# Performance work log

Measured on AMD Instinct MI355X. Metric: run time of the kernel, lower is better.

The kernel has to match this reference:

```python
"""Hybrid bidirectional encoder trunk (2 layers), applied with the same weights to two request batches.

Inputs:  x_prompt (BATCH, SEQ, D_MODEL), x_sample (DEC_BATCH, DEC_SEQ, D_MODEL), plus weights.
Outputs: (y_prompt (BATCH, SEQ, D_MODEL), y_sample (DEC_BATCH, DEC_SEQ, D_MODEL)).

Each layer: h += 1/2 SwiGLU(RMSNorm(h)); h += Mixer(RMSNorm(h)); h += 1/2 SwiGLU(RMSNorm(h)).
Even layers: Mixer = [A: dilated sliding-window attention (mixture of dilations, ALiBi) ||
                      B: GQA with per-head RMS-normed q/k and 2-D axial rotary positions],
             one combined input projection, outputs concatenated into one output projection.
Odd layers:  Mixer = C: windowed (+-128) GQA with a learned per-head sink logit and ALiBi.
Final RMSNorm.
"""
import jax, jax.numpy as jnp
from jax import lax
import numpy as np

D_MODEL = 1024
BATCH = 1
SEQ = 16384
DEPTH = 2
DEC_BATCH = 4
DEC_SEQ = 4096

HEAD_DIM = 64
GRID_W = 64
BLOCK = 128
D_FF = 2816
EPS = 1e-6
NEG = -1e30
A_HEADS = 8
A_BRANCHES = ((128, 1), (512, 4), (2048, 16))
B_Q_HEADS = 8
B_KV_HEADS = 2
ROPE_THETA = 10000.0
C_Q_HEADS = 16
C_KV_HEADS = 4
C_WINDOW = 128

N_EVEN = (DEPTH + 1) // 2
N_ODD = DEPTH // 2
A_W = A_HEADS * HEAD_DIM
BQ_W = B_Q_HEADS * HEAD_DIM
BKV_W = B_KV_HEADS * HEAD_DIM
AB_COLS = 3 * A_W + BQ_W + 2 * BKV_W
AB_OUT = A_W + BQ_W
CQ_W = C_Q_HEADS * HEAD_DIM
CKV_W = C_KV_HEADS * HEAD_DIM
C_COLS = CQ_W + 2 * CKV_W


def alibi_slopes(n):
    return jnp.asarray(2.0 ** (-8.0 * (np.arange(n) + 1) / n), dtype=jnp.float32)


def rmsnorm(x, g):
    xf = x.astype(jnp.float32)
    y = xf * lax.rsqrt(jnp.mean(xf * xf, axis=-1, keepdims=True) + EPS)
    return (y * g.astype(jnp.float32)).astype(x.dtype)


def swiglu(x, w1, w3, w2):
    return (jax.nn.silu(x @ w1) * (x @ w3)) @ w2


def dilated_attention(q, k, v, slopes):
    """q,k,v: (B,T,H,Dh). Each branch gathers keys at offsets d*j, |d*j| <= window/2.
    Branch outputs are combined weighted by their softmax denominators."""
    bsz, T, H, Dh = q.shape
    nb = T // BLOCK
    scale = Dh ** -0.5
    offsets = [np.arange(-(w // (2 * d)), w // (2 * d) + 1) * d for (w, d) in A_BRANCHES]
    qb = q.reshape(bsz, nb, BLOCK, H, Dh).swapaxes(0, 1)
    starts = jnp.arange(nb) * BLOCK

    def one_block(args):
        qblk, start = args
        qf = qblk.astype(jnp.float32) * scale
        qpos = start + jnp.arange(BLOCK)
        ms, ls, os_ = [], [], []
        for off in offsets:
            off_j = jnp.asarray(off, dtype=jnp.int32)
            idx = qpos[:, None] + off_j[None, :]
            valid = (idx >= 0) & (idx < T)
            idxc = jnp.clip(idx, 0, T - 1)
            kg = jnp.take(k, idxc, axis=1).astype(jnp.float32)
            vg = jnp.take(v, idxc, axis=1).astype(jnp.float32)
            s = jnp.einsum('bqhd,bqkhd->bhqk', qf, kg)
            s = s - slopes[:, None, None] * jnp.abs(off_j.astype(jnp.float32))[None, None, :]
            s = jnp.where(valid[None, None], s, NEG)
            m = jnp.max(s, axis=-1, keepdims=True)
            p = jnp.exp(s - m)
            l = jnp.sum(p, axis=-1, keepdims=True)
            o = jnp.einsum('bhqk,bqkhd->bhqd', p, vg) / l
            ms.append(m); ls.append(l); os_.append(o)
        m_all = jnp.stack(ms)
        wgt = jnp.exp(m_all - jnp.max(m_all, axis=0, keepdims=True)) * jnp.stack(ls)
        out = jnp.sum(wgt * jnp.stack(os_), axis=0) / jnp.sum(wgt, axis=0)
        return out.transpose(0, 2, 1, 3)

    out = lax.map(one_block, (qb, starts))
    return out.swapaxes(0, 1).reshape(bsz, T, H, Dh)


def axial_rope(T):
    rows = T // GRID_W
    row = jnp.repeat(jnp.arange(rows), GRID_W).astype(jnp.float32)
    col = jnp.tile(jnp.arange(GRID_W), rows).astype(jnp.float32)
    half = HEAD_DIM // 2
    freqs = ROPE_THETA ** (-jnp.arange(0, half, 2, dtype=jnp.float32) / half)
    ang = jnp.concatenate([row[:, None] * freqs, col[:, None] * freqs], axis=-1)
    return jnp.cos(ang)[:, None, :], jnp.sin(ang)[:, None, :]


def apply_rope(x, cos, sin):
    xf = x.astype(jnp.float32)
    x1, x2 = xf[..., 0::2], xf[..., 1::2]
    r = jnp.stack([x1 * cos - x2 * sin, x1 * sin + x2 * cos], axis=-1)
    return r.reshape(xf.shape)


def global_gqa(q, k, v):
    """q: (B,T,Hq,Dh) f32, k,v: (B,T,Hkv,Dh). Dense bidirectional, 128-query blocks."""
    bsz, T, Hq, Dh = q.shape
    Hkv = k.shape[2]
    G = Hq // Hkv
    nb = T // BLOCK
    scale = Dh ** -0.5
    kf = k.astype(jnp.float32)
    vf = v.astype(jnp.float32)
    qb = (q * scale).reshape(bsz, nb, BLOCK, Hkv, G, Dh).swapaxes(0, 1)

    def one_block(qblk):
        s = jnp.einsum('bqhgd,bkhd->bhgqk', qblk, kf)
        p = jax.nn.softmax(s, axis=-1)
        return jnp.einsum('bhgqk,bkhd->bqhgd', p, vf)

    out = lax.map(one_block, qb)
    return out.swapaxes(0, 1).reshape(bsz, T, Hq, Dh)


def banded_sink_gqa(q, k, v, sinks, slopes):
    """q: (B,T,Hq,Dh), k,v: (B,T,Hkv,Dh); |t-s| <= C_WINDOW, ALiBi, per-head sink logit."""
    bsz, T, Hq, Dh = q.shape
    Hkv = k.shape[2]
    G = Hq // Hkv
    nb = T // BLOCK
    scale = Dh ** -0.5
    qb = q.astype(jnp.float32).reshape(bsz, nb, BLOCK, Hkv, G, Dh) * scale

    def band(x):
        xp = jnp.pad(x.astype(jnp.float32), ((0, 0), (BLOCK, BLOCK), (0, 0), (0, 0)))
        xp = xp.reshape(bsz, nb + 2, BLOCK, Hkv, Dh)
        return jnp.concatenate([xp[:, :-2], xp[:, 1:-1], xp[:, 2:]], axis=2)

    kw, vw = band(k), band(v)
    rel = (jnp.arange(3 * BLOCK) - BLOCK)[None, :] - jnp.arange(BLOCK)[:, None]
    kpos = (jnp.arange(nb) * BLOCK)[:, None] + jnp.arange(3 * BLOCK)[None, :] - BLOCK
    valid = (jnp.abs(rel)[None] <= C_WINDOW) & ((kpos >= 0) & (kpos < T))[:, None, :]
    s = jnp.einsum('bnqhgd,bnkhd->bnhgqk', qb, kw)
    s = s - slopes.reshape(Hkv, G)[:, :, None, None] * jnp.abs(rel).astype(jnp.float32)
    s = jnp.where(valid[None, :, None, None], s, NEG)
    sk = sinks.astype(jnp.float32).reshape(Hkv, G)[:, :, None, None]
    m = jnp.maximum(jnp.max(s, axis=-1, keepdims=True), sk)
    p = jnp.exp(s - m)
    denom = jnp.sum(p, axis=-1, keepdims=True) + jnp.exp(sk - m)
    o = jnp.einsum('bnhgqk,bnkhd->bnqhgd', p / denom, vw)
    return o.reshape(bsz, T, Hq, Dh)


def mixer_ab(u, w_in, w_out, q_gain, k_gain):
    bsz, T, _ = u.shape
    proj = u @ w_in
    splits = list(np.cumsum([A_W, A_W, A_W, BQ_W, BKV_W]))
    aq, ak, av, bq, bk, bv = jnp.split(proj, splits, axis=-1)
    shp = lambda t, h: t.reshape(bsz, T, h, HEAD_DIM)
    a_out = dilated_attention(shp(aq, A_HEADS), shp(ak, A_HEADS), shp(av, A_HEADS), alibi_slopes(A_HEADS))
    cos, sin = axial_rope(T)
    bqh = apply_rope(rmsnorm(shp(bq, B_Q_HEADS), q_gain), cos, sin)
    bkh = apply_rope(rmsnorm(shp(bk, B_KV_HEADS), k_gain), cos, sin)
    b_out = global_gqa(bqh, bkh, shp(bv, B_KV_HEADS))
    cat = jnp.concatenate([a_out.reshape(bsz, T, A_W), b_out.reshape(bsz, T, BQ_W)], axis=-1).astype(u.dtype)
    return cat @ w_out


def mixer_c(u, w_in, w_out, sinks):
    bsz, T, _ = u.shape
    proj = u @ w_in
    cq, ck, cv = jnp.split(proj, [CQ_W, CQ_W + CKV_W], axis=-1)
    o = banded_sink_gqa(cq.reshape(bsz, T, C_Q_HEADS, HEAD_DIM), ck.reshape(bsz, T, C_KV_HEADS, HEAD_DIM),
                        cv.reshape(bsz, T, C_KV_HEADS, HEAD_DIM), sinks, alibi_slopes(C_Q_HEADS))
    return o.reshape(bsz, T, CQ_W).astype(u.dtype) @ w_out


def trunk(x, norm_g, ffn_w1, ffn_w3, ffn_w2, ab_w_in, ab_w_out, ab_q_gain, ab_k_gain,
          c_w_in, c_w_out, c_sink, final_g):
    h = x
    for layer in range(DEPTH):
        h = h + 0.5 * swiglu(rmsnorm(h, norm_g[layer, 0]), ffn_w1[layer, 0], ffn_w3[layer, 0], ffn_w2[layer, 0])
        u = rmsnorm(h, norm_g[layer, 1])
        i = layer // 2
        if layer % 2 == 0:
            h = h + mixer_ab(u, ab_w_in[i], ab_w_out[i], ab_q_gain[i], ab_k_gain[i])
        else:
            h = h + mixer_c(u, c_w_in[i], c_w_out[i], c_sink[i])
        h = h + 0.5 * swiglu(rmsnorm(h, norm_g[layer, 2]), ffn_w1[layer, 1], ffn_w3[layer, 1], ffn_w2[layer, 1])
    return rmsnorm(h, final_g)


def setup_inputs(seed: int = 0) -> dict:
    key = jax.random.key(seed)
    ks = jax.random.split(key, 16)
    f32 = jnp.float32
    nrm = lambda k, shape, fan_in: jax.random.normal(k, shape, f32) * (fan_in ** -0.5)
    return {
        "x_prompt": jax.random.normal(ks[0], (BATCH, SEQ, D_MODEL), f32),
        "x_sample": jax.random.normal(ks[1], (DEC_BATCH, DEC_SEQ, D_MODEL), f32),
        "norm_g": 1.0 + 0.01 * jax.random.normal(ks[2], (DEPTH, 3, D_MODEL), f32),
        "ffn_w1": nrm(ks[3], (DEPTH, 2, D_MODEL, D_FF), D_MODEL),
        "ffn_w3": nrm(ks[4], (DEPTH, 2, D_MODEL, D_FF), D_MODEL),
        "ffn_w2": nrm(ks[5], (DEPTH, 2, D_FF, D_MODEL), D_FF),
        "ab_w_in": nrm(ks[6], (N_EVEN, D_MODEL, AB_COLS), D_MODEL),
        "ab_w_out": nrm(ks[7], (N_EVEN, AB_OUT, D_MODEL), AB_OUT),
        "ab_q_gain": 1.0 + 0.01 * jax.random.normal(ks[8], (N_EVEN, HEAD_DIM), f32),
        "ab_k_gain": 1.0 + 0.01 * jax.random.normal(ks[9], (N_EVEN, HEAD_DIM), f32),
        "c_w_in": nrm(ks[10], (N_ODD, D_MODEL, C_COLS), D_MODEL),
        "c_w_out": nrm(ks[11], (N_ODD, CQ_W, D_MODEL), CQ_W),
        "c_sink": jax.random.normal(ks[12], (N_ODD, C_Q_HEADS), f32),
        "final_g": 1.0 + 0.01 * jax.random.normal(ks[13], (D_MODEL,), f32),
    }


def reference(x_prompt, x_sample, norm_g, ffn_w1, ffn_w3, ffn_w2, ab_w_in, ab_w_out, ab_q_gain, ab_k_gain,
              c_w_in, c_w_out, c_sink, final_g):
    y_prompt = trunk(x_prompt, norm_g, ffn_w1, ffn_w3, ffn_w2, ab_w_in, ab_w_out, ab_q_gain, ab_k_gain,
                     c_w_in, c_w_out, c_sink, final_g)
    y_sample = trunk(x_sample, norm_g, ffn_w1, ffn_w3, ffn_w2, ab_w_in, ab_w_out, ab_q_gain, ab_k_gain,
                     c_w_in, c_w_out, c_sink, final_g)
    return (y_prompt, y_sample)
```

## Files before the change

### kernel.hip

```cpp
#include <hip/hip_runtime.h>
#include <hip/hip_cooperative_groups.h>
#include <cstdio>
namespace cg = cooperative_groups;

typedef unsigned short bf16_t;
typedef short bf16x8 __attribute__((ext_vector_type(8)));
typedef float f32x16 __attribute__((ext_vector_type(16)));
#define DI __device__ __forceinline__
#define OPAQUE_TID(v) int v = threadIdx.x; asm volatile("" : "+v"(v))
#define MFMA32(a, b, c) __builtin_amdgcn_mfma_f32_32x32x16_bf16((a), (b), (c), 0, 0, 0)

constexpr int NTOK = 32768, DM = 1024, DFF = 2816;
constexpr int PROMPT_T = 16384, SAMPLE_T = 4096;
constexpr float EPS = 1e-6f;
constexpr float LOG2E = 1.4426950408889634f;

constexpr size_t W_UPA = 0, W_DNA = 5767168, W_UPB = 8650752, W_DNB = 14417920, W_IN = 17301504, W_OUT = 19660800, W_TOTAL = 20709376;

struct Params {
  const float* x_prompt; const float* x_sample; const float* norm_g; const float* w1; const float* w3; const float* w2;
  const float* ab_w_in; const float* ab_w_out; const float* ab_qg; const float* ab_kg;
  const float* c_w_in; const float* c_w_out; const float* c_sink; const float* final_g;
  float* h; bf16_t* wts; bf16_t* xn; bf16_t* big; unsigned* bar; float* ssq; bf16_t* h16;
  int ffn_chunks; int pad;
// ... 188 lines not shown
  const unsigned ldsw = (unsigned)wid * 1024u;
  const int aoff = lds_byte(wr * 64 + fr, fq * 8), boff = lds_byte(wc * 32 + fr, fq * 8);
#define PG8_SA(b, h) (((b) * 2 + (h)) * HTB)
#define PG8_SB(b, h) ((4 + (b) * 2 + (h)) * HTB)
#define PG8_STAGE(bufoff, gbase, voff) do { _Pragma("unroll") for (int _i = 0; _i < 2; ++_i) \
    __builtin_amdgcn_global_load_lds((const unsigned*)((const char*)(gbase) + (voff)[_i]), (PG8_LAS unsigned*)(lds + (bufoff) + ldsw + _i * 8192), 16, 0, 0); } while (0)
#define PG8_LDA(dst, b, h) do { _Pragma("unroll") for (int m = 0; m < 4; ++m) _Pragma("unroll") for (int k = 0; k < 2; ++k) dst[m][k] = *(const PG8_LAS bf16x8*)(lds + PG8_SA(b, h) + aoff + m * 2048 + k * 1024); } while (0)
#define PG8_LDB(dst, b, h) do { _Pragma("unroll") for (int n = 0; n < 2; ++n) _Pragma("unroll") for (int k = 0; k < 2; ++k) dst[n][k] = *(const PG8_LAS bf16x8*)(lds + PG8_SB(b, h) + boff + n * 2048 + k * 1024); } while (0)
#define PG8_MMA(ai, bj, At, Bt) do { __builtin_amdgcn_s_setprio(1); _Pragma("unroll") for (int m = 0; m < 4; ++m) _Pragma("unroll") for (int n = 0; n < 2; ++n) _Pragma("unroll") for (int k = 0; k < 2; ++k) \
    acc[ai][bj][m][n] = __builtin_amdgcn_mfma_f32_16x16x32_bf16(Bt[n][k], At[m][k], acc[ai][bj][m][n], 0, 0, 0); __builtin_amdgcn_s_setprio(0); } while (0)
#define PG8_WAIT_V(n) asm volatile("s_waitcnt vmcnt(" #n ")" ::: "memory")
#define PG8_WAIT_L(n) asm volatile("s_waitcnt lgkmcnt(" #n ")" ::: "memory")
#define PG8_BAR __builtin_amdgcn_s_barrier()
#define PG8_SCHED __builtin_amdgcn_sched_barrier(0)
  Unit cur, nxt; int ui = 0;
  if (!S.next(0, cur)) return;
  f32x4 acc[2][2][4][2];
  E.init(acc, cur, wr, wc, fr, fq);
#define PG8_RTAB(unit, buf) do { if constexpr (Epi::NEEDS_R) { const int rr_ = tid >> 1, hf_ = tid & 1; \
    const float4* sp_ = (const float4*)(E.ssq + (size_t)((unit).pm * BM + rr_) * 16 + hf_ * 8); const float4 a_ = sp_[0], b_ = sp_[1]; \
    float ss_ = a_.x + a_.y + a_.z + a_.w + b_.x + b_.y + b_.z + b_.w; ss_ += __shfl_xor(ss_, 1); \
    if (!hf_) ((PG8_LAS float*)(lds + RT_OFF))[(buf) * 256 + rr_] = rsqrtf(ss_ * (1.0f / DM) + EPS); } } while (0)
  PG8_RTAB(cur, 0);
  bf16x8 At[4][2], B0[2][2], B1[2][2];
  const char* cA = (const char*)gA + (size_t)cur.pm * tstep; const char* cB = (const char*)gBt + (size_t)cur.pn * tstep;
  PG8_STAGE(PG8_SB(0, 0), cB, voffB); PG8_STAGE(PG8_SA(0, 0), cA, voffA); PG8_STAGE(PG8_SB(0, 1), cB + hstep, voffB); PG8_STAGE(PG8_SA(0, 1), cA + hstep, voffA);
  if (wr == 1) PG8_BAR;
  PG8_WAIT_V(4); PG8_BAR;
  PG8_STAGE(PG8_SB(1, 0), cB + kstep, voffB); PG8_STAGE(PG8_SA(1, 0), cA + kstep, voffA); PG8_STAGE(PG8_SB(1, 1), cB + hstep + kstep, voffB);
  PG8_WAIT_V(6); PG8_BAR;
  for (;;) {
    const bool has_next = S.next(ui + 1, nxt);
    const char* nA = has_next ? (const char*)gA + (size_t)nxt.pm * tstep : cA; const char* nB = has_next ? (const char*)gBt + (size_t)nxt.pn * tstep : cB;
    for (int t = 0; t < nt; t += 2) {
      const bool last = (t == nt - 2);
      const char* a1 = cA + (size_t)(t + 1) * kstep;
      const char* a2 = last ? nA : cA + (size_t)(t + 2) * kstep; const char* b2 = last ? nB : cB + (size_t)(t + 2) * kstep;
      const char* a3 = a2 + kstep; const char* b3 = b2 + kstep;
      PG8_LDB(B0, 0, 0); PG8_SCHED; PG8_LDA(At, 0, 0); PG8_STAGE(PG8_SA(1, 1), a1 + hstep, voffA);
      PG8_WAIT_L(8); PG8_BAR; PG8_WAIT_L(0); PG8_MMA(0, 0, At, B0); PG8_BAR; PG8_SCHED;
      PG8_LDB(B1, 0, 1); PG8_STAGE(PG8_SB(0, 0), b2, voffB);
      PG8_BAR; PG8_WAIT_L(0); PG8_MMA(0, 1, At, B1); PG8_BAR;
      PG8_LDA(At, 0, 1); PG8_STAGE(PG8_SA(0, 0), a2, voffA);
      PG8_BAR; PG8_WAIT_L(0); PG8_MMA(1, 0, At, B0); PG8_BAR; PG8_SCHED;
      PG8_STAGE(PG8_SB(0, 1), b2 + hstep, voffB);
      PG8_WAIT_V(6); PG8_BAR; PG8_MMA(1, 1, At, B1); PG8_BAR;
      PG8_LDB(B0, 1, 0); PG8_SCHED; PG8_LDA(At, 1, 0); PG8_STAGE(PG8_SA(0, 1), a2 + hstep, voffA);
      PG8_WAIT_L(8); PG8_BAR; PG8_WAIT_L(0); PG8_MMA(0, 0, At, B0); PG8_BAR; PG8_SCHED;
      PG8_LDB(B1, 1, 1); PG8_STAGE(PG8_SB(1, 0), b3, voffB);
      PG8_BAR; PG8_WAIT_L(0); PG8_MMA(0, 1, At, B1); PG8_BAR;
      PG8_LDA(At, 1, 1); PG8_STAGE(PG8_SA(1, 0), a3, voffA);
      PG8_BAR; PG8_WAIT_L(0); PG8_MMA(1, 0, At, B0); PG8_BAR; PG8_SCHED;
      PG8_STAGE(PG8_SB(1, 1), b3 + hstep, voffB);
      PG8_WAIT_V(6); PG8_BAR; PG8_MMA(1, 1, At, B1); PG8_BAR;
    }
    E(acc, cur, wr, wc, fr, fq, (const PG8_LAS float*)(lds + RT_OFF) + (ui & 1) * 256);
    if (!has_next) break;
    E.init(acc, nxt, wr, wc, fr, fq);
    PG8_RTAB(nxt, (ui + 1) & 1);
    cur = nxt; cA = nA; cB = nB; ++ui;
  }
  PG8_WAIT_V(0);
  if (wr == 0) PG8_BAR;
  PG8_BAR;
#undef PG8_RTAB
#undef PG8_SA
#undef PG8_SB
#undef PG8_STAGE
#undef PG8_LDA
#undef PG8_LDB
#undef PG8_MMA
#undef PG8_WAIT_V
#undef PG8_WAIT_L
#undef PG8_BAR
#undef PG8_SCHED
}

DI void bprep_phase(const Params& p) {
  OPAQUE_TID(tid);
  const int pi = tid & 31, tl = tid >> 5;
  const float fr = exp2f(-(float)((pi & 15) * 2) * (1.0f / 32.0f) * 13.287712379549449f);
  const float qg0 = p.ab_qg[2 * pi], qg1 = p.ab_qg[2 * pi + 1], kg0 = p.ab_kg[2 * pi], kg1 = p.ab_kg[2 * pi + 1];
  for (int t = blockIdx.x * 16 + tl; t < NTOK; t += gridDim.x * 16) {
    const int pos = (t < PROMPT_T) ? t : ((t - PROMPT_T) & (SAMPLE_T - 1));
    const float ang = (float)((pi < 16) ? (pos >> 6) : (pos & 63)) * fr;
    const float cs = __cosf(ang), sn = __sinf(ang);
    unsigned* rowp = (unsigned*)(p.big + (size_t)t * 2304);
#pragma unroll
    for (int hd = 0; hd < 10; ++hd) {
      const int col = (hd < 8) ? (1536 + hd * 64) : (2048 + (hd - 8) * 64);
      unsigned u = rowp[(col >> 1) + pi];
      float x1 = bflo(u), x2 = bfhi(u);
      float ss = x1 * x1 + x2 * x2;
#pragma unroll
      for (int o = 16; o > 0; o >>= 1) ss += __shfl_xor(ss, o);
      const float r = rsqrtf(ss * (1.0f / 64.0f) + EPS);
      x1 = x1 * r * ((hd < 8) ? qg0 : kg0); x2 = x2 * r * ((hd < 8) ? qg1 : kg1);
      rowp[(col >> 1) + pi] = pack2(x1 * cs - x2 * sn, x1 * sn + x2 * cs);
    }
  }
}

template <int MODE>
DI void naive_attn(const Params& p, const bf16_t* __restrict__ proj, int ld, int qoff, int koff, int voff, int nqh, int G, bf16_t* cat, int cat_off) {
  const int total = NTOK * nqh;
  for (int idx = blockIdx.x * 256 + threadIdx.x; idx < total; idx += gridDim.x * 256) {
    const int head = idx / NTOK, t = idx % NTOK, hk = head / G;
    const int seq_base = (t < PROMPT_T) ? 0 : (PROMPT_T + ((t - PROMPT_T) / SAMPLE_T) * SAMPLE_T);
    const int T = (t < PROMPT_T) ? PROMPT_T : SAMPLE_T;
    const int pos = t - seq_base;
    float q[64], o[64];
    { const uint4* qp = (const uint4*)(proj + (size_t)t * ld + qoff + head * 64);
#pragma unroll
      for (int c = 0; c < 8; ++c) { uint4 v = qp[c]; q[8*c] = bflo(v.x); q[8*c+1] = bfhi(v.x); q[8*c+2] = bflo(v.y); q[8*c+3] = bfhi(v.y); q[8*c+4] = bflo(v.z); q[8*c+5] = bfhi(v.z); q[8*c+6] = bflo(v.w); q[8*c+7] = bfhi(v.w); } }
#pragma unroll
    for (int d = 0; d < 64; ++d) o[d] = 0.f;
    float m = -1e30f, l = 0.f, slope = 0.f;
    if (MODE == 0) slope = exp2f(-(float)(head + 1));
    if (MODE == 2) { slope = exp2f(-0.5f * (float)(head + 1)); m = p.c_sink[head]; l = 1.f; }
    const int nkeys = (MODE == 0) ? 387 : (MODE == 1 ? T : 257);
    for (int j = 0; j < nkeys; ++j) {
      int off;
      if (MODE == 0) { const int br = j / 129, jj = j % 129 - 64; off = jj * (br == 0 ? 1 : (br == 1 ? 4 : 16)); }
      else if (MODE == 1) off = j - pos;
      else off = j - 128;
      const int kp = pos + off;
      if (kp < 0 || kp >= T) continue;
      const uint4* kptr = (const uint4*)(proj + (size_t)(seq_base + kp) * ld + koff + hk * 64);
      float s = 0.f;
#pragma unroll
      for (int c = 0; c < 8; ++c) { uint4 v = kptr[c];
        s += q[8*c] * bflo(v.x) + q[8*c+1] * bfhi(v.x) + q[8*c+2] * bflo(v.y) + q[8*c+3] * bfhi(v.y) + q[8*c+4] * bflo(v.z) + q[8*c+5] * bfhi(v.z) + q[8*c+6] * bflo(v.w) + q[8*c+7] * bfhi(v.w); }
      s *= 0.125f;
      if (MODE != 1) s -= slope * fabsf((float)off);
      const float mn = fmaxf(m, s); const float al = __expf(m - mn), pw = __expf(s - mn);
      m = mn; l = l * al + pw;
      const uint4* vptr = (const uint4*)(proj + (size_t)(seq_base + kp) * ld + voff + hk * 64);
#pragma unroll
      for (int c = 0; c < 8; ++c) { uint4 v = vptr[c];
        o[8*c] = o[8*c] * al + pw * bflo(v.x); o[8*c+1] = o[8*c+1] * al + pw * bfhi(v.x); o[8*c+2] = o[8*c+2] * al + pw * bflo(v.y); o[8*c+3] = o[8*c+3] * al + pw * bfhi(v.y);
        o[8*c+4] = o[8*c+4] * al + pw * bflo(v.z); o[8*c+5] = o[8*c+5] * al + pw * bfhi(v.z); o[8*c+6] = o[8*c+6] * al + pw * bflo(v.w); o[8*c+7] = o[8*c+7] * al + pw * bfhi(v.w); }
    }
    const float inv = 1.f / l;
    uint4* op = (uint4*)(cat + (size_t)t * DM + cat_off + head * 64);
#pragma unroll
    for (int c = 0; c < 8; ++c) { uint4 v; v.x = pack2(o[8*c] * inv, o[8*c+1] * inv); v.y = pack2(o[8*c+2] * inv, o[8*c+3] * inv); v.z = pack2(o[8*c+4] * inv, o[8*c+5] * inv); v.w = pack2(o[8*c+6] * inv, o[8*c+7] * inv); op[c] = v; }
  }
}

typedef short s16x4 __attribute__((ext_vector_type(4)));
typedef __attribute__((address_space(3))) s16x4* lds_s16x4_ptr;
DI s16x4 vtr(const char* p) { return __builtin_amdgcn_ds_read_tr16_b64_v4i16((lds_s16x4_ptr)p); }

template <int MODE, int NQ>
DI void attn_unit(const bf16_t* __restrict__ proj, int ld, int seq_base, int kt0, int kt1, int koff, int voff,
                  int q0w, int qoff, int ooff, float slope2, float sink2, bf16_t* __restrict__ cat, char* lds) {
  OPAQUE_TID(tid);
  const int lane = tid & 63, wave = tid >> 6, r32 = lane & 31, hh = lane >> 5;
  constexpr float C2 = 0.125f * LOG2E;
  constexpr int NS = 6;
  bf16x8 qf[NQ][4];
#pragma unroll
  for (int nq = 0; nq < NQ; ++nq) { const bf16_t* qp = proj + (size_t)(seq_base + q0w + 32 * nq + r32) * ld + qoff + hh * 8;
#pragma unroll
    for (int ks = 0; ks < 4; ++ks) qf[nq][ks] = *(const bf16x8*)(qp + ks * 16); }
  f32x16 o[NQ][2];
  float m2[NQ], l[NQ];
#pragma unroll
  for (int nq = 0; nq < NQ; ++nq) { m2[nq] = (MODE == 2) ? sink2 : -1e30f; l[nq] = 0.f;
#pragma unroll
    for (int r = 0; r < 16; ++r) { o[nq][0][r] = 0.f; o[nq][1][r] = 0.f; } }
  PG8_LAS unsigned char* L = (PG8_LAS unsigned char*)lds;
  const bf16_t* kg = proj + (size_t)(seq_base + lane) * ld + koff + wave * 8;
  const bf16_t* vg = proj + (size_t)(seq_base + (wave & 3) * 16 + (lane >> 2)) * ld + voff + ((wave >> 2) * 4 + (lane & 3)) * 8;
  const unsigned sdst = (unsigned)__builtin_amdgcn_readfirstlane(wave * 1024);
#define ATT_ISSUE(tile, slot) do { const size_t go_ = (size_t)(tile) * 64 * ld; \
    __builtin_amdgcn_global_load_lds((const unsigned*)(kg + go_), (PG8_LAS unsigned*)(L + (slot) * 16384 + sdst), 16, 0, 0); \
    __builtin_amdgcn_global_load_lds((const unsigned*)(vg + go_), (PG8_LAS unsigned*)(L + (slot) * 16384 + 8192 + sdst), 16, 0, 0); } while (0)
  const int ktl = kt1 - 1;
  constexpr int TAB_OFF = 6 * 16384, TAB_N = 2560, TAB_ZERO = 1280;
  if (MODE == 0) {
    float* tab = (float*)(lds + TAB_OFF);
    for (int e = tid; e < TAB_N; e += 512) {
      const int oo = e - TAB_ZERO, aa = oo < 0 ? -oo : oo;
      const int c = (aa <= 64 ? 1 : 0) + (((oo & 3) == 0 && aa <= 256) ? 1 : 0) + (((oo & 15) == 0 && aa <= 1024) ? 1 : 0);
      tab[e] = c ? (-slope2 * (float)aa + (c == 1 ? 0.f : (c == 2 ? 1.f : 1.5849625007f))) : -1e30f;
    }
  }
  if (MODE == 2) {
    float* tab = (float*)(lds + TAB_OFF) + (wave & 3) * 384;
#pragma unroll
    for (int i = 0; i < 3; ++i) { const int e = (wave >> 2) * 64 + lane + 128 * i; const int oo = e - 192, aa = oo < 0 ? -oo : oo; tab[e] = (aa <= 128) ? -slope2 * (float)aa : -1e30f; }
  }
  ATT_ISSUE(kt0, 0); ATT_ISSUE((kt0 + 1 < ktl ? kt0 + 1 : ktl), 1); ATT_ISSUE((kt0 + 2 < ktl ? kt0 + 2 : ktl), 2); ATT_ISSUE((kt0 + 3 < ktl ? kt0 + 3 : ktl), 3);
  asm volatile("s_waitcnt vmcnt(6) lgkmcnt(0)\n\ts_barrier" ::: "memory");
  const int kfo = hh * 1024 + r32 * 16;
  const int vfo = 8192 + (4 * hh + ((lane & 15) >> 2)) * 64 + ((lane >> 4) & 1) * 32 + (lane & 3) * 8;
  const bool g2 = wave >= 4;
  f32x16 s[NQ][2];
  bf16x8 pf[NQ][4];
  auto tile_active = [&](int kt) -> bool { return (MODE != 0) || ((kt * 64 + 63 >= q0w - 1024) && (kt * 64 <= q0w + 32 * NQ - 1 + 1024)); };
  auto QK = [&](int slot) {
    const char* kb_ = lds + slot * 16384 + kfo;
#pragma unroll
    for (int nq = 0; nq < NQ; ++nq)
#pragma unroll
      for (int r = 0; r < 16; ++r) { s[nq][0][r] = 0.f; s[nq][1][r] = 0.f; }
#pragma unroll
    for (int ks = 0; ks < 4; ++ks) {
      const bf16x8 k0 = *(const bf16x8*)(kb_ + ks * 2048), k1 = *(const bf16x8*)(kb_ + ks * 2048 + 512);
#pragma unroll
      for (int nq = 0; nq < NQ; ++nq) { s[nq][0] = MFMA32(k0, qf[nq][ks], s[nq][0]); s[nq][1] = MFMA32(k1, qf[nq][ks], s[nq][1]); }
    }
  };
  auto SM = [&](int kt) {
#pragma unroll
    for (int nq = 0; nq < NQ; ++nq) {
      f32x16& s0 = s[nq][0]; f32x16& s1 = s[nq][1];
      float mx = -1e30f;
      if (MODE == 1) {
      } else if (MODE == 0) {
        const float* tb = (const float*)(lds + TAB_OFF) + (kt * 64 + 4 * hh - (q0w + 32 * nq + r32) + TAB_ZERO);
#pragma unroll
        for (int r = 0; r < 16; ++r) {
          const float va = fmaf(s0[r], C2, tb[(r & 3) + 8 * (r >> 2)]), vb = fmaf(s1[r], C2, tb[(r & 3) + 8 * (r >> 2) + 32]);
          s0[r] = va; s1[r] = vb; mx = fmaxf(mx, fmaxf(va, vb));
        }
      } else {
        const float* tb = (const float*)(lds + TAB_OFF) + (wave & 3) * 384 + (kt * 64 + 4 * hh - (q0w + 32 * nq + r32) + 192);
#pragma unroll
        for (int r = 0; r < 16; ++r) {
          const float va = fmaf(s0[r], C2, tb[(r & 3) + 8 * (r >> 2)]), vb = fmaf(s1[r], C2, tb[(r & 3) + 8 * (r >> 2) + 32]);
          s0[r] = va; s1[r] = vb; mx = fmaxf(mx, fmaxf(va, vb));
        }
      }
      float mn;
      if (MODE == 1) {
        mn = sink2;
      } else {
        if (__any(mx > m2[nq] + 8.f)) {
          mx = fmaxf(mx, __shfl_xor(mx, 32));
          mn = fmaxf(m2[nq], mx);
          const float alpha = __builtin_amdgcn_exp2f(m2[nq] - mn);
          l[nq] *= alpha;
#pragma unroll
          for (int r = 0; r < 16; ++r) { o[nq][0][r] *= alpha; o[nq][1][r] *= alpha; }
          m2[nq] = mn;
        }
        mn = m2[nq];
      }
      float ls = 0.f;
#pragma unroll
      for (int r = 0; r < 16; ++r) {
        float pa, pb;
        if (MODE == 1) { pa = __builtin_amdgcn_exp2f(fmaf(s0[r], C2, -mn)); pb = __builtin_amdgcn_exp2f(fmaf(s1[r], C2, -mn)); }
        else { pa = __builtin_amdgcn_exp2f(s0[r] - mn); pb = __builtin_amdgcn_exp2f(s1[r] - mn); }
        s0[r] = pa; s1[r] = pb; ls += pa + pb;
      }
      l[nq] += ls;
#pragma unroll
      for (int ks = 0; ks < 4; ++ks) {
        uint4 t4;
        const int rb = 8 * (ks & 1);
        if (ks < 2) { t4.x = pack2(s0[rb], s0[rb + 1]); t4.y = pack2(s0[rb + 2], s0[rb + 3]); t4.z = pack2(s0[rb + 4], s0[rb + 5]); t4.w = pack2(s0[rb + 6], s0[rb + 7]); }
        else { t4.x = pack2(s1[rb], s1[rb + 1]); t4.y = pack2(s1[rb + 2], s1[rb + 3]); t4.z = pack2(s1[rb + 4], s1[rb + 5]); t4.w = pack2(s1[rb + 6], s1[rb + 7]); }
        pf[nq][ks] = __builtin_bit_cast(bf16x8, t4);
      }
    }
  };
  auto PV = [&](int slot) {
    const char* vb_ = lds + slot * 16384 + vfo;
#pragma unroll
    for (int ks = 0; ks < 4; ++ks) {
      const s16x4 a0 = vtr(vb_ + ks * 1024), a1 = vtr(vb_ + ks * 1024 + 512);
      const s16x4 b0 = vtr(vb_ + 4096 + ks * 1024), b1 = vtr(vb_ + 4096 + ks * 1024 + 512);
      const bf16x8 v0 = __builtin_shufflevector(a0, a1, 0, 1, 2, 3, 4, 5, 6, 7);
      const bf16x8 v1 = __builtin_shufflevector(b0, b1, 0, 1, 2, 3, 4, 5, 6, 7);
#pragma unroll
      for (int nq = 0; nq < NQ; ++nq) { o[nq][0] = MFMA32(v0, pf[nq][ks], o[nq][0]); o[nq][1] = MFMA32(v1, pf[nq][ks], o[nq][1]); }
    }
  };
  int slot = 0, sp = 0;
  for (int kt = kt0; kt < kt1; ++kt) {
    { const int tn = (kt + 4 < ktl) ? kt + 4 : ktl; int s4 = slot + 4; if (s4 >= NS) s4 -= NS; ATT_ISSUE(tn, s4); }
    const bool act = tile_active(kt);
    if (!g2) {
      if (act) { QK(slot); SM(kt); PV(slot); }
    } else {
      if (kt > kt0 && tile_active(kt - 1)) PV(sp);
      if (act) { QK(slot); SM(kt); }
    }
    asm volatile("s_waitcnt vmcnt(6) lgkmcnt(0)\n\ts_barrier" ::: "memory");
    sp = slot; slot = (slot + 1 == NS) ? 0 : slot + 1;
  }
  if (g2 && tile_active(ktl)) PV(sp);
  asm volatile("s_waitcnt vmcnt(0)\n\ts_barrier" ::: "memory");
#undef ATT_ISSUE
#pragma unroll
  for (int nq = 0; nq < NQ; ++nq) {
    float lt = l[nq] + __shfl_xor(l[nq], 32);
    if (MODE == 2) lt += __builtin_amdgcn_exp2f(sink2 - m2[nq]);
    const float inv = 1.f / lt;
    bf16_t* op = cat + (size_t)(seq_base + q0w + 32 * nq + r32) * DM + ooff + 4 * hh;
#pragma unroll
    for (int g = 0; g < 4; ++g) {
      uint2 a, b;
      a.x = pack2(o[nq][0][4 * g] * inv, o[nq][0][4 * g + 1] * inv); a.y = pack2(o[nq][0][4 * g + 2] * inv, o[nq][0][4 * g + 3] * inv);
      b.x = pack2(o[nq][1][4 * g] * inv, o[nq][1][4 * g + 1] * inv); b.y = pack2(o[nq][1][4 * g + 2] * inv, o[nq][1][4 * g + 3] * inv);
      *(uint2*)(op + 8 * g) = a; *(uint2*)(op + 32 + 8 * g) = b;
    }
  }
}

DI void attn_phase_l0(const Params& p, char* lds) {
  OPAQUE_TID(tid0);
  const int wave = tid0 >> 6;
  float mref;
  { float gq = fabsf(p.ab_qg[tid0 & 63]), gk = fabsf(p.ab_kg[tid0 & 63]);
#pragma unroll
    for (int o = 32; o > 0; o >>= 1) { gq = fmaxf(gq, __shfl_xor(gq, o)); gk = fmaxf(gk, __shfl_xor(gk, o)); }
    mref = 8.f * gq * gk * LOG2E; }
  for (int u = blockIdx.x; u < 1536; u += gridDim.x) {
    if (u < 512) {
      int seq_base, T, kvh, qt;
      if (u < 256) { seq_base = 0; T = PROMPT_T; kvh = u >> 7; qt = u & 127; }
      else { const int v = u - 256; seq_base = PROMPT_T + (v >> 6) * SAMPLE_T; T = SAMPLE_T; kvh = (v >> 5) & 1; qt = v & 31; }
      const int head = kvh * 4 + (wave & 3);
      attn_unit<1, 2>(p.big, 2304, seq_base, 0, T >> 6, 2048 + kvh * 64, 2176 + kvh * 64, qt * 128 + (wave >> 2) * 64, 1536 + head * 64, 512 + head * 64, 0.f, mref, p.xn, lds);
    } else {
      const int v = u - 512, head = v >> 7, tok0 = (v & 127) * 256;
      const int seq_base = (tok0 < PROMPT_T) ? 0 : (PROMPT_T + ((tok0 - PROMPT_T) / SAMPLE_T) * SAMPLE_T);
      const int T = (tok0 < PROMPT_T) ? PROMPT_T : SAMPLE_T;
      const int q0b = tok0 - seq_base;
      int kt0 = (q0b - 1024) >> 6; if (kt0 < 0) kt0 = 0;
      int kt1 = ((q0b + 255 + 1024) >> 6) + 1; if (kt1 > (T >> 6)) kt1 = T >> 6;
      attn_unit<0, 1>(p.big, 2304, seq_base, kt0, kt1, 512 + head * 64, 1024 + head * 64, q0b + wave * 32, head * 64, head * 64,
                   exp2f(-(float)(head + 1)) * LOG2E, 0.f, p.xn, lds);
    }
  }
}

DI void attn_phase_l1(const Params& p, char* lds) {
  OPAQUE_TID(tid0);
  const int wave = tid0 >> 6;
  for (int u = blockIdx.x; u < 2048; u += gridDim.x) {
    const int kvh = u >> 9, tok0 = (u & 511) * 64;
    const int seq_base = (tok0 < PROMPT_T) ? 0 : (PROMPT_T + ((tok0 - PROMPT_T) / SAMPLE_T) * SAMPLE_T);
    const int T = (tok0 < PROMPT_T) ? PROMPT_T : SAMPLE_T;
    const int q0 = tok0 - seq_base, head = kvh * 4 + (wave & 3);
    int kt0 = (q0 - 128) >> 6; if (kt0 < 0) kt0 = 0;
    int kt1 = ((q0 + 63 + 128) >> 6) + 1; if (kt1 > (T >> 6)) kt1 = T >> 6;
    attn_unit<2, 1>(p.big, 1536, seq_base, kt0, kt1, 1024 + kvh * 64, 1280 + kvh * 64, q0 + (wave >> 2) * 32, head * 64, head * 64,
                 exp2f(-0.5f * (float)(head + 1)) * LOG2E, p.c_sink[head] * LOG2E, p.xn, lds);
  }
}

#define XB_TMO      128
#define XB_XCNT(j)  (256  + 64 * (j))
#define XB_XSUB(j)  (1280 + 64 * (j))
#define XB_XGEN(j)  (2304 + 64 * (j))
#define XB_TOP      3328
#define XB_TOPGEN   3392
#define XCD_BAR_WORDS 3456
#define XB_SPIN_CAP (1u << 22)
DI unsigned xb_ld(unsigned* p) { return __hip_atomic_load(p, __ATOMIC_RELAXED, __HIP_MEMORY_SCOPE_AGENT); }
DI unsigned xb_add(unsigned* p, unsigned v) { return __hip_atomic_fetch_add(p, v, __ATOMIC_RELAXED, __HIP_MEMORY_SCOPE_AGENT); }
DI unsigned xb_xcc_id() { return (unsigned)__builtin_amdgcn_s_getreg((3 << 11) | 20) & 0xFu; }
#define XB_SPIN(cond, bar) do { unsigned _sp = 0; while (cond) { __builtin_amdgcn_s_sleep(1); \
    if ((++_sp & 255u) == 0u) { if (xb_ld(&(bar)[XB_TMO])) break; if (_sp > XB_SPIN_CAP) { atomicAdd(&(bar)[XB_TMO], 1u); break; } } } } while (0)
struct XcdBarrier { unsigned* bar; unsigned x; volatile unsigned* st; };
DI void xcd_barrier_complete(unsigned* bar, unsigned x, unsigned& nloc, unsigned& nx) {
  const unsigned G = gridDim.x;
  unsigned sum, cnt, mine, sp = 0u;
  for (;;) {
    sum = 0u; cnt = 0u; mine = 0u;
#pragma unroll
    for (unsigned j = 0; j < 16; ++j) { const unsigned c = xb_ld(&bar[XB_XCNT(j)]); sum += c; cnt += (c > 0u) ? 1u : 0u; mine = (j == x) ? c : mine; }
    if (sum == G) break;
    __builtin_amdgcn_s_sleep(1);
    if ((++sp & 255u) == 0u) { if (xb_ld(&bar[XB_TMO])) break; if (sp > XB_SPIN_CAP) { atomicAdd(&bar[XB_TMO], 1u); break; } }
  }
  nloc = mine > 0u ? mine : 1u; nx = cnt > 0u ? cnt : 1u;
}
DI void xcd_barrier(const XcdBarrier& b) {
  asm volatile("s_waitcnt vmcnt(0)" ::: "memory");
  __syncthreads();
  if (threadIdx.x == 0) {
    unsigned* bar = b.bar;
    __builtin_amdgcn_s_waitcnt(0);
    unsigned nloc = b.st[0], nx = b.st[1];
    if (nloc == 0u) { xcd_barrier_complete(bar, b.x, nloc, nx); b.st[0] = nloc; b.st[1] = nx; }
    const unsigned old = xb_add(&bar[XB_XSUB(b.x)], 1u);
    const unsigned gen = old / nloc;
    if (old + 1u == (gen + 1u) * nloc) {
      __builtin_amdgcn_fence(__ATOMIC_RELEASE, "agent");
      asm volatile("s_waitcnt vmcnt(0)" ::: "memory");
      const unsigned og = xb_add(&bar[XB_TOP], 1u);
      const unsigned tg = og / nx;
      if (og + 1u == (tg + 1u) * nx) xb_add(&bar[XB_TOPGEN], 1u);
      else XB_SPIN(xb_ld(&bar[XB_TOPGEN]) == tg, bar);
      __builtin_amdgcn_fence(__ATOMIC_ACQUIRE, "agent");
      xb_add(&bar[XB_XGEN(b.x)], 1u);
      asm volatile("s_waitcnt vmcnt(0)" ::: "memory");
    } else {
      XB_SPIN(xb_ld(&bar[XB_XGEN(b.x)]) == gen, bar);
      __builtin_amdgcn_fence(__ATOMIC_ACQUIRE, "agent");
      asm volatile("s_waitcnt vmcnt(0)" ::: "memory");
    }
  }
  __syncthreads();
}

__global__ void __launch_bounds__(512) fwd_megakernel(Params p) {
  cg::grid_group grid = cg::this_grid();
  __shared__ __attribute__((aligned(1024))) char lds[8 * HTB + 64 + 2048];
  volatile unsigned* bst = (volatile unsigned*)(lds + 8 * HTB);
  if (threadIdx.x < 2) bst[threadIdx.x] = 0u;
  __syncthreads();
  XcdBarrier xb; xb.bar = p.bar; xb.x = xb_xcc_id(); xb.st = bst;
  if (threadIdx.x == 0) (void)xb_add(&p.bar[XB_XCNT(xb.x)], 1u);
  convert_phase(p, 0, (float*)lds);
  init_phase(p);
  grid.sync();
  for (int layer = 0; layer < 2; ++layer) {
    for (int f = 0; f < 2; ++f) {
      if (f == 1) {
        if (layer == 0) gemm_phase(p.h16, p.wts + W_IN, NTOK, 2304, DM, EpiProj{p.big, 2304, p.ssq}, lds);
        else gemm_phase(p.h16, p.wts + W_IN, NTOK, 1536, DM, EpiProj{p.big, 1536, p.ssq}, lds);
        xcd_barrier(xb);
        if (layer == 0) {
          bprep_phase(p);
          xcd_barrier(xb);
          attn_phase_l0(p, lds);
        } else {
          attn_phase_l1(p, lds);
        }
        xcd_barrier(xb);
        gemm_phase(p.xn, p.wts + W_OUT, NTOK, DM, DM, EpiResid{p.h16, p.h16, 1.0f, p.ssq}, lds);
        xcd_barrier(xb);
      }
      const int rows = NTOK / p.ffn_chunks;
      const bool last = (layer == 1 && f == 1);
      for (int c = 0; c < p.ffn_chunks; ++c) {
        const size_t ro = (size_t)c * rows;
        gemm_phase(p.h16 + ro * DM, p.wts + (f ? W_UPB : W_UPA), rows, 2 * DFF, DM, EpiUp{p.big, p.ssq + ro * 16}, lds);
        xcd_barrier(xb);
        gemm_phase(p.big, p.wts + (f ? W_DNB : W_DNA), rows, DM, DFF, EpiResid{p.h16 + ro * DM, (last ? p.xn : p.h16) + ro * DM, 0.5f, p.ssq + ro * 16}, lds);
        xcd_barrier(xb);
      }
    }
    if (layer == 0) { convert_phase(p, 1, (float*)lds); xcd_barrier(xb); }
  }
  final_norm_phase(p);
}

extern "C" void kernel_launch(void* const* d_in, const int* in_sizes, int n_in, void* d_out, int out_size, void* d_ws, size_t ws_size, hipStream_t stream) {
  static int grid_blocks = 0;
  if (!grid_blocks) {
    int dev = 0, cus = 0, per_cu = 0;
    hipGetDevice(&dev);
    hipDeviceGetAttribute(&cus, hipDeviceAttributeMultiprocessorCount, dev);
    hipOccupancyMaxActiveBlocksPerMultiprocessor(&per_cu, fwd_megakernel, 512, 0);
    if (per_cu > 1) per_cu = 1;
    if (per_cu < 1) per_cu = 1;
    grid_blocks = cus * per_cu;
  }
  Params p{};
  p.x_prompt = (const float*)d_in[0]; p.x_sample = (const float*)d_in[1]; p.norm_g = (const float*)d_in[2];
  p.w1 = (const float*)d_in[3]; p.w3 = (const float*)d_in[4]; p.w2 = (const float*)d_in[5];
  p.ab_w_in = (const float*)d_in[6]; p.ab_w_out = (const float*)d_in[7]; p.ab_qg = (const float*)d_in[8]; p.ab_kg = (const float*)d_in[9];
  p.c_w_in = (const float*)d_in[10]; p.c_w_out = (const float*)d_in[11]; p.c_sink = (const float*)d_in[12]; p.final_g = (const float*)d_in[13];
  p.h = (float*)d_out;
  char* ws = (char*)d_ws;
  const size_t MiB = 1024 * 1024;
  p.wts = (bf16_t*)ws;
  p.xn = (bf16_t*)(ws + 40 * MiB);
  p.big = (bf16_t*)(ws + 104 * MiB);
  p.ffn_chunks = (ws_size >= 283 * MiB) ? 1 : 2;
  { const size_t tail = (p.ffn_chunks == 1 ? 280 : 250) * MiB; p.bar = (unsigned*)(ws + tail); p.ssq = (float*)(ws + tail + 65536); }
  p.h16 = (bf16_t*)d_out;
  hipMemsetAsync(p.bar, 0, XCD_BAR_WORDS * sizeof(unsigned), stream);
  p.pad = 0;
  void* args[] = {&p};
  hipError_t e = hipLaunchCooperativeKernel((void*)fwd_megakernel, dim3(grid_blocks), dim3(512), args, 0, stream);
  if (e != hipSuccess) fprintf(stderr, "cooperative launch failed: %s (grid %d)\n", hipGetErrorString(e), grid_blocks);
}
```

Measured before the change: 3.890 ms.

## Split dilated attention far branch into strided pass with partial softmax merge

After: 3.798 ms. -2.4%, faster.

```diff
diff --git a/kernel.hip b/kernel.hip
--- a/kernel.hip
+++ b/kernel.hip
@@ -364,39 +364,56 @@
 typedef __attribute__((address_space(3))) s16x4* lds_s16x4_ptr;
 DI s16x4 vtr(const char* p) { return __builtin_amdgcn_ds_read_tr16_b64_v4i16((lds_s16x4_ptr)p); }
 
-template <int MODE, int NQ>
+template <int MODE, int NQ, int TS>
 DI void attn_unit(const bf16_t* __restrict__ proj, int ld, int seq_base, int kt0, int kt1, int koff, int voff,
-                  int q0w, int qoff, int ooff, float slope2, float sink2, bf16_t* __restrict__ cat, char* lds) {
+                  int q0w, int qoff, int ooff, float slope2, float sink2, bf16_t* __restrict__ cat, char* lds, float* part_o, float* part_ml) {
   OPAQUE_TID(tid);
   const int lane = tid & 63, wave = tid >> 6, r32 = lane & 31, hh = lane >> 5;
   constexpr float C2 = 0.125f * LOG2E;
   constexpr int NS = 6;
   bf16x8 qf[NQ][4];
 #pragma unroll
-  for (int nq = 0; nq < NQ; ++nq) { const bf16_t* qp = proj + (size_t)(seq_base + q0w + 32 * nq + r32) * ld + qoff + hh * 8;
+  for (int nq = 0; nq < NQ; ++nq) { const bf16_t* qp = proj + (size_t)(seq_base + TS * (q0w + 32 * nq + r32)) * ld + qoff + hh * 8;
 #pragma unroll
     for (int ks = 0; ks < 4; ++ks) qf[nq][ks] = *(const bf16x8*)(qp + ks * 16); }
   f32x16 o[NQ][2];
   float m2[NQ], l[NQ];
 #pragma unroll
-  for (int nq = 0; nq < NQ; ++nq) { m2[nq] = (MODE == 2) ? sink2 : -1e30f; l[nq] = 0.f;
-#pragma unroll
-    for (int r = 0; r < 16; ++r) { o[nq][0][r] = 0.f; o[nq][1][r] = 0.f; } }
+  for (int nq = 0; nq < NQ; ++nq) {
+    if (MODE == 0) {
+      const size_t tok = (size_t)(seq_base + q0w + 32 * nq + r32);
+      const float* po = part_o + tok * 512 + ooff + 4 * hh; const float* pm = part_ml + (tok * 8 + (ooff >> 6)) * 2;
+      m2[nq] = pm[0]; l[nq] = hh ? 0.f : pm[1];
+#pragma unroll
+      for (int g = 0; g < 4; ++g) { const float4 a = *(const float4*)(po + 8 * g), b = *(const float4*)(po + 32 + 8 * g);
+        o[nq][0][4 * g] = a.x; o[nq][0][4 * g + 1] = a.y; o[nq][0][4 * g + 2] = a.z; o[nq][0][4 * g + 3] = a.w;
+        o[nq][1][4 * g] = b.x; o[nq][1][4 * g + 1] = b.y; o[nq][1][4 * g + 2] = b.z; o[nq][1][4 * g + 3] = b.w; }
+    } else {
+      m2[nq] = (MODE == 2) ? sink2 : -1e30f; l[nq] = 0.f;
+#pragma unroll
+      for (int r = 0; r < 16; ++r) { o[nq][0][r] = 0.f; o[nq][1][r] = 0.f; }
+    }
+  }
   PG8_LAS unsigned char* L = (PG8_LAS unsigned char*)lds;
-  const bf16_t* kg = proj + (size_t)(seq_base + lane) * ld + koff + wave * 8;
-  const bf16_t* vg = proj + (size_t)(seq_base + (wave & 3) * 16 + (lane >> 2)) * ld + voff + ((wave >> 2) * 4 + (lane & 3)) * 8;
+  const int kkey_ = wave * 8 + (lane >> 3);
+  const bf16_t* kg = proj + (size_t)(seq_base + TS * kkey_) * ld + koff + (((lane & 7) ^ ((kkey_ >> 1) & 7)) * 8);
+  const bf16_t* vg = proj + (size_t)(seq_base + TS * ((wave & 3) * 16 + (lane >> 2))) * ld + voff + ((wave >> 2) * 4 + (lane & 3)) * 8;
   const unsigned sdst = (unsigned)__builtin_amdgcn_readfirstlane(wave * 1024);
-#define ATT_ISSUE(tile, slot) do { const size_t go_ = (size_t)(tile) * 64 * ld; \
+#define ATT_ISSUE(tile, slot) do { const size_t go_ = (size_t)(tile) * 64 * TS * ld; \
     __builtin_amdgcn_global_load_lds((const unsigned*)(kg + go_), (PG8_LAS unsigned*)(L + (slot) * 16384 + sdst), 16, 0, 0); \
     __builtin_amdgcn_global_load_lds((const unsigned*)(vg + go_), (PG8_LAS unsigned*)(L + (slot) * 16384 + 8192 + sdst), 16, 0, 0); } while (0)
   const int ktl = kt1 - 1;
-  constexpr int TAB_OFF = 6 * 16384, TAB_N = 2560, TAB_ZERO = 1280;
-  if (MODE == 0) {
+  constexpr int TAB_OFF = 6 * 16384, TAB_N = (MODE == 3) ? 640 : 1024, TAB_ZERO = TAB_N / 2;
+  if (MODE == 0 || MODE == 3) {
     float* tab = (float*)(lds + TAB_OFF);
     for (int e = tid; e < TAB_N; e += 512) {
       const int oo = e - TAB_ZERO, aa = oo < 0 ? -oo : oo;
-      const int c = (aa <= 64 ? 1 : 0) + (((oo & 3) == 0 && aa <= 256) ? 1 : 0) + (((oo & 15) == 0 && aa <= 1024) ? 1 : 0);
-      tab[e] = c ? (-slope2 * (float)aa + (c == 1 ? 0.f : (c == 2 ? 1.f : 1.5849625007f))) : -1e30f;
+      if (MODE == 0) {
+        const int c = (aa <= 64 ? 1 : 0) + (((oo & 3) == 0 && aa <= 256) ? 1 : 0) + (((oo & 15) == 0 && aa <= 256) ? 1 : 0);
+        tab[e] = c ? (-slope2 * (float)aa + (c == 1 ? 0.f : (c == 2 ? 1.f : 1.5849625007f))) : -1e30f;
+      } else {
+        tab[e] = (aa >= 17 && aa <= 64) ? -slope2 * (float)(16 * aa) : -1e30f;
+      }
     }
   }
   if (MODE == 2) {
@@ -406,21 +423,24 @@
   }
   ATT_ISSUE(kt0, 0); ATT_ISSUE((kt0 + 1 < ktl ? kt0 + 1 : ktl), 1); ATT_ISSUE((kt0 + 2 < ktl ? kt0 + 2 : ktl), 2); ATT_ISSUE((kt0 + 3 < ktl ? kt0 + 3 : ktl), 3);
   asm volatile("s_waitcnt vmcnt(6) lgkmcnt(0)\n\ts_barrier" ::: "memory");
-  const int kfo = hh * 1024 + r32 * 16;
+  int kfo4[4];
+#pragma unroll
+  for (int ks = 0; ks < 4; ++ks) kfo4[ks] = r32 * 128 + (((2 * ks + hh) ^ ((r32 >> 1) & 7)) << 4);
   const int vfo = 8192 + (4 * hh + ((lane & 15) >> 2)) * 64 + ((lane >> 4) & 1) * 32 + (lane & 3) * 8;
   const bool g2 = wave >= 4;
   f32x16 s[NQ][2];
   bf16x8 pf[NQ][4];
-  auto tile_active = [&](int kt) -> bool { return (MODE != 0) || ((kt * 64 + 63 >= q0w - 1024) && (kt * 64 <= q0w + 32 * NQ - 1 + 1024)); };
+  constexpr int WIN = (MODE == 0) ? 256 : 64;
+  auto tile_active = [&](int kt) -> bool { return (MODE != 0 && MODE != 3) || ((kt * 64 + 63 >= q0w - WIN) && (kt * 64 <= q0w + 32 * NQ - 1 + WIN)); };
   auto QK = [&](int slot) {
-    const char* kb_ = lds + slot * 16384 + kfo;
+    const char* kb_ = lds + slot * 16384;
 #pragma unroll
     for (int nq = 0; nq < NQ; ++nq)
 #pragma unroll
       for (int r = 0; r < 16; ++r) { s[nq][0][r] = 0.f; s[nq][1][r] = 0.f; }
 #pragma unroll
     for (int ks = 0; ks < 4; ++ks) {
-      const bf16x8 k0 = *(const bf16x8*)(kb_ + ks * 2048), k1 = *(const bf16x8*)(kb_ + ks * 2048 + 512);
+      const bf16x8 k0 = *(const bf16x8*)(kb_ + kfo4[ks]), k1 = *(const bf16x8*)(kb_ + kfo4[ks] + 4096);
 #pragma unroll
       for (int nq = 0; nq < NQ; ++nq) { s[nq][0] = MFMA32(k0, qf[nq][ks], s[nq][0]); s[nq][1] = MFMA32(k1, qf[nq][ks], s[nq][1]); }
     }
@@ -431,7 +451,7 @@
       f32x16& s0 = s[nq][0]; f32x16& s1 = s[nq][1];
       float mx = -1e30f;
       if (MODE == 1) {
-      } else if (MODE == 0) {
+      } else if (MODE == 0 || MODE == 3) {
         const float* tb = (const float*)(lds + TAB_OFF) + (kt * 64 + 4 * hh - (q0w + 32 * nq + r32) + TAB_ZERO);
 #pragma unroll
         for (int r = 0; r < 16; ++r) {
@@ -508,6 +528,21 @@
   if (g2 && tile_active(ktl)) PV(sp);
   asm volatile("s_waitcnt vmcnt(0)\n\ts_barrier" ::: "memory");
 #undef ATT_ISSUE
+  if (MODE == 3) {
+#pragma unroll
+    for (int nq = 0; nq < NQ; ++nq) {
+      const float lt = l[nq] + __shfl_xor(l[nq], 32);
+      const size_t tok = (size_t)(seq_base + TS * (q0w + 32 * nq + r32));
+      float* po = part_o + tok * 512 + ooff + 4 * hh; float* pm = part_ml + (tok * 8 + (ooff >> 6)) * 2;
+      if (hh == 0) { pm[0] = m2[nq]; pm[1] = lt; }
+#pragma unroll
+      for (int g = 0; g < 4; ++g) {
+        *(float4*)(po + 8 * g) = make_float4(o[nq][0][4 * g], o[nq][0][4 * g + 1], o[nq][0][4 * g + 2], o[nq][0][4 * g + 3]);
+        *(float4*)(po + 32 + 8 * g) = make_float4(o[nq][1][4 * g], o[nq][1][4 * g + 1], o[nq][1][4 * g + 2], o[nq][1][4 * g + 3]);
+      }
+    }
+    return;
+  }
 #pragma unroll
   for (int nq = 0; nq < NQ; ++nq) {
     float lt = l[nq] + __shfl_xor(l[nq], 32);
@@ -524,9 +559,28 @@
   }
 }
 
+DI void attn_far_phase(const Params& p, char* lds) {
+  OPAQUE_TID(tid0);
+  const int wave = tid0 >> 6;
+  float* part_o = p.h + (size_t)NTOK * 512;
+  float* part_ml = (float*)(p.big + (size_t)NTOK * 2304);
+  for (int u = blockIdx.x; u < 1024; u += gridDim.x) {
+    const int head = u >> 7, v = u & 127;
+    int seq_base, T16, rho, n0;
+    if (v < 64) { seq_base = 0; T16 = PROMPT_T / 16; rho = v >> 2; n0 = (v & 3) * 256; }
+    else { const int w = v - 64; seq_base = PROMPT_T + (w >> 4) * SAMPLE_T; T16 = SAMPLE_T / 16; rho = w & 15; n0 = 0; }
+    int kt0 = (n0 - 64) >> 6; if (kt0 < 0) kt0 = 0;
+    int kt1 = ((n0 + 255 + 64) >> 6) + 1; if (kt1 > (T16 >> 6)) kt1 = T16 >> 6;
+    attn_unit<3, 1, 16>(p.big, 2304, seq_base + rho, kt0, kt1, 512 + head * 64, 1024 + head * 64, n0 + wave * 32, head * 64, head * 64,
+                        exp2f(-(float)(head + 1)) * LOG2E, 0.f, p.xn, lds, part_o, part_ml);
+  }
+}
+
 DI void attn_phase_l0(const Params& p, char* lds) {
   OPAQUE_TID(tid0);
   const int wave = tid0 >> 6;
+  float* part_o = p.h + (size_t)NTOK * 512;
+  float* part_ml = (float*)(p.big + (size_t)NTOK * 2304);
   float mref;
   { float gq = fabsf(p.ab_qg[tid0 & 63]), gk = fabsf(p.ab_kg[tid0 & 63]);
 #pragma unroll
@@ -538,16 +592,16 @@
       if (u < 256) { seq_base = 0; T = PROMPT_T; kvh = u >> 7; qt = u & 127; }
       else { const int v = u - 256; seq_base = PROMPT_T + (v >> 6) * SAMPLE_T; T = SAMPLE_T; kvh = (v >> 5) & 1; qt = v & 31; }
       const int head = kvh * 4 + (wave & 3);
-      attn_unit<1, 2>(p.big, 2304, seq_base, 0, T >> 6, 2048 + kvh * 64, 2176 + kvh * 64, qt * 128 + (wave >> 2) * 64, 1536 + head * 64, 512 + head * 64, 0.f, mref, p.xn, lds);
+      attn_unit<1, 2, 1>(p.big, 2304, seq_base, 0, T >> 6, 2048 + kvh * 64, 2176 + kvh * 64, qt * 128 + (wave >> 2) * 64, 1536 + head * 64, 512 + head * 64, 0.f, mref, p.xn, lds, nullptr, nullptr);
     } else {
       const int v = u - 512, head = v >> 7, tok0 = (v & 127) * 256;
       const int seq_base = (tok0 < PROMPT_T) ? 0 : (PROMPT_T + ((tok0 - PROMPT_T) / SAMPLE_T) * SAMPLE_T);
       const int T = (tok0 < PROMPT_T) ? PROMPT_T : SAMPLE_T;
       const int q0b = tok0 - seq_base;
-      int kt0 = (q0b - 1024) >> 6; if (kt0 < 0) kt0 = 0;
-      int kt1 = ((q0b + 255 + 1024) >> 6) + 1; if (kt1 > (T >> 6)) kt1 = T >> 6;
-      attn_unit<0, 1>(p.big, 2304, seq_base, kt0, kt1, 512 + head * 64, 1024 + head * 64, q0b + wave * 32, head * 64, head * 64,
-                   exp2f(-(float)(head + 1)) * LOG2E, 0.f, p.xn, lds);
+      int kt0 = (q0b - 256) >> 6; if (kt0 < 0) kt0 = 0;
+      int kt1 = ((q0b + 255 + 256) >> 6) + 1; if (kt1 > (T >> 6)) kt1 = T >> 6;
+      attn_unit<0, 1, 1>(p.big, 2304, seq_base, kt0, kt1, 512 + head * 64, 1024 + head * 64, q0b + wave * 32, head * 64, head * 64,
+                         exp2f(-(float)(head + 1)) * LOG2E, 0.f, p.xn, lds, part_o, part_ml);
     }
   }
 }
@@ -562,8 +616,8 @@
     const int q0 = tok0 - seq_base, head = kvh * 4 + (wave & 3);
     int kt0 = (q0 - 128) >> 6; if (kt0 < 0) kt0 = 0;
     int kt1 = ((q0 + 63 + 128) >> 6) + 1; if (kt1 > (T >> 6)) kt1 = T >> 6;
-    attn_unit<2, 1>(p.big, 1536, seq_base, kt0, kt1, 1024 + kvh * 64, 1280 + kvh * 64, q0 + (wave >> 2) * 32, head * 64, head * 64,
-                 exp2f(-0.5f * (float)(head + 1)) * LOG2E, p.c_sink[head] * LOG2E, p.xn, lds);
+    attn_unit<2, 1, 1>(p.big, 1536, seq_base, kt0, kt1, 1024 + kvh * 64, 1280 + kvh * 64, q0 + (wave >> 2) * 32, head * 64, head * 64,
+                       exp2f(-0.5f * (float)(head + 1)) * LOG2E, p.c_sink[head] * LOG2E, p.xn, lds, nullptr, nullptr);
   }
 }
 
@@ -642,6 +696,7 @@
         xcd_barrier(xb);
         if (layer == 0) {
           bprep_phase(p);
+          attn_far_phase(p, lds);
           xcd_barrier(xb);
           attn_phase_l0(p, lds);
         } else {
```
